# Kernel optimization log

Hardware: AMD Instinct MI355X
Metric: run time of the kernel (lower is better)

The kernel has to match this reference:

```python
"""Hybrid bidirectional encoder block (Hymba-style parallel head groups).

Each layer: sandwich RMSNorm around (a) a token-mixing sub-layer whose single
combined input projection is partitioned between a bidirectional RWKV-7 time
mixer (16 heads x 64) and a Conformer convolution module (1024 channels),
whose outputs are concatenated into one output projection, and (b) a dense
squared-ReLU MLP (4*D_MODEL).

Inputs : x_prompt (BATCH, SEQ, D_MODEL), x_sample (DEC_BATCH, DEC_SEQ, D_MODEL),
         per-layer weights stacked on a leading DEPTH axis.
Outputs: (y_prompt (BATCH, SEQ, D_MODEL), y_sample (DEC_BATCH, DEC_SEQ, D_MODEL)).
"""
import jax, jax.numpy as jnp
from jax import lax

D_MODEL = 2048
BATCH = 2
SEQ = 8192
DEPTH = 1
DEC_BATCH = 1
DEC_SEQ = 8192

D_RWKV = D_MODEL // 2
D_CONV = D_MODEL - D_RWKV
HEAD_DIM = 64
N_HEADS = D_RWKV // HEAD_DIM
DECAY_LORA = 64
AAA_LORA = 64
GATE_LORA = 160
CONV_WIDTH = 31
CONV_HALF = CONV_WIDTH // 2
D_FF = 4 * D_MODEL
RMS_EPS = 1e-6
LN_EPS = 1e-5
GN_EPS = 64e-5
L2_EPS = 1e-12
RWKV_COLS = 3 * D_RWKV + 2 * DECAY_LORA + 2 * AAA_LORA + GATE_LORA
IN_COLS = RWKV_COLS + 2 * D_CONV


def _rms(x, g):
    xf = x.astype(jnp.float32)
    y = xf * lax.rsqrt(jnp.mean(xf * xf, axis=-1, keepdims=True) + RMS_EPS)
    return (y * g.astype(jnp.float32)).astype(x.dtype)


def _centred_shift(z, mu_prev, mu_next):
    zp = jnp.pad(z, ((0, 0), (1, 0), (0, 0)))[:, :-1]
    zn = jnp.pad(z, ((0, 0), (0, 1), (0, 0)))[:, 1:]
    return z + mu_prev * (zp - z) + mu_next * (zn - z)


def _wkv_scan(r, w, k, v, kk, a, reverse):
    B, T, H, N = r.shape

    def step(S, inp):
        r_t, w_t, k_t, v_t, kk_t, a_t = inp
        sa = jnp.einsum('bhvk,bhk->bhv', S, kk_t)
        S = (S * w_t[:, :, None, :]
             - jnp.einsum('bhv,bhk->bhvk', sa, kk_t * a_t)
             + jnp.einsum('bhv,bhk->bhvk', v_t, k_t))
        y = jnp.einsum('bhvk,bhk->bhv', S, r_t)
        return S, y

    xs = tuple(jnp.swapaxes(t, 0, 1) for t in (r, w, k, v, kk, a))
    S0 = jnp.zeros((B, H, N, N), jnp.float32)
    _, y = lax.scan(step, S0, xs, reverse=reverse)
    return jnp.swapaxes(y, 0, 1)


def _heads(t):
    B, T, _ = t.shape
    return t.reshape(B, T, N_HEADS, HEAD_DIM)


def _rwkv_direction(r, k, v, kk, xw, xa, w0, w2, a0, a2, k_a, reverse):
    w_log = -jax.nn.softplus(-(w0 + jnp.tanh(xw) @ w2)) - 0.5
    w = jnp.exp(-jnp.exp(w_log))
    a = jax.nn.sigmoid(a0 + xa @ a2)
    k_mod = k * (1.0 + (a - 1.0) * k_a)
    return _wkv_scan(_heads(r), _heads(w), _heads(k_mod), _heads(v), kk, _heads(a), reverse)


def _layer(x, g_pre_mix, w_in, mu_prev, mu_next, w0_f, w2_f, w0_b, w2_b,
           a0_f, a2_f, a0_b, a2_b, g2, k_k, k_a, r_k, gn_w, gn_b,
           dw_w, dw_b, cln_w, cln_b, w_out, g_post_mix, g_pre_mlp,
           w_up, w_down, g_post_mlp):
    B, T, _ = x.shape
    h = _rms(x, g_pre_mix)
    z = h @ w_in
    z_rwkv = _centred_shift(z[..., :RWKV_COLS], mu_prev, mu_next).astype(jnp.float32)
    z_conv = z[..., RWKV_COLS:]

    o = 0
    r = z_rwkv[..., o:o + D_RWKV]; o += D_RWKV
    k = z_rwkv[..., o:o + D_RWKV]; o += D_RWKV
    v = z_rwkv[..., o:o + D_RWKV]; o += D_RWKV
    xw_f = z_rwkv[..., o:o + DECAY_LORA]; o += DECAY_LORA
    xw_b = z_rwkv[..., o:o + DECAY_LORA]; o += DECAY_LORA
    xa_f = z_rwkv[..., o:o + AAA_LORA]; o += AAA_LORA
    xa_b = z_rwkv[..., o:o + AAA_LORA]; o += AAA_LORA
    xg = z_rwkv[..., o:o + GATE_LORA]

    f32 = lambda t: t.astype(jnp.float32)
    g = jax.nn.sigmoid(xg) @ f32(g2)
    kk = _heads(k * f32(k_k))
    kk = kk / jnp.maximum(jnp.sqrt(jnp.sum(kk * kk, axis=-1, keepdims=True)), L2_EPS)

    y_f = _rwkv_direction(r, k, v, kk, xw_f, xa_f, f32(w0_f), f32(w2_f), f32(a0_f), f32(a2_f), f32(k_a), False)
    y_b = _rwkv_direction(r, k, v, kk, xw_b, xa_b, f32(w0_b), f32(w2_b), f32(a0_b), f32(a2_b), f32(k_a), True)
    y = y_f + y_b

    mu = jnp.mean(y, axis=-1, keepdims=True)
    var = jnp.mean(jnp.square(y - mu), axis=-1, keepdims=True)
    y = ((y - mu) * lax.rsqrt(var + GN_EPS)).reshape(B, T, D_RWKV) * f32(gn_w) + f32(gn_b)
    rh, kh, vh = _heads(r), _heads(k), _heads(v)
    bonus = (jnp.sum(rh * kh * f32(r_k), axis=-1, keepdims=True) * vh).reshape(B, T, D_RWKV)
    o_rwkv = ((y + bonus) * g).astype(x.dtype)

    u = z_conv[..., :D_CONV] * jax.nn.sigmoid(z_conv[..., D_CONV:])
    c = lax.conv_general_dilated(u, dw_w[:, None, :], window_strides=(1,),
                                 padding=((CONV_HALF, CONV_HALF),),
                                 dimension_numbers=('NWC', 'WIO', 'NWC'),
                                 feature_group_count=D_CONV) + dw_b
    cf = c.astype(jnp.float32)
    cm = jnp.mean(cf, axis=-1, keepdims=True)
    cv = jnp.mean(jnp.square(cf - cm), axis=-1, keepdims=True)
    cf = (cf - cm) * lax.rsqrt(cv + LN_EPS) * f32(cln_w) + f32(cln_b)
    o_conv = jax.nn.silu(cf).astype(x.dtype)

    mix = jnp.concatenate([o_rwkv, o_conv], axis=-1) @ w_out
    x = x + _rms(mix, g_post_mix)

    hm = _rms(x, g_pre_mlp)
    ff = jnp.square(jax.nn.relu(hm @ w_up)) @ w_down
    return x + _rms(ff, g_post_mlp)


def _trunk(x, weights):
    for l in range(DEPTH):
        x = _layer(x, *[p[l] for p in weights])
    return x


def setup_inputs(seed: int = 0) -> dict:
    key = jax.random.key(seed)
    ks = jax.random.split(key, 32)
    nrm = lambda k, shape, s: jax.random.normal(k, shape, jnp.float32) * s
    L = DEPTH
    return {
        "x_prompt": nrm(ks[0], (BATCH, SEQ, D_MODEL), 1.0),
        "x_sample": nrm(ks[1], (DEC_BATCH, DEC_SEQ, D_MODEL), 1.0),
        "g_pre_mix": 1.0 + nrm(ks[2], (L, D_MODEL), 0.02),
        "w_in": nrm(ks[3], (L, D_MODEL, IN_COLS), D_MODEL ** -0.5),
        "mu_prev": jax.random.uniform(ks[4], (L, RWKV_COLS), jnp.float32, 0.0, 0.5),
        "mu_next": jax.random.uniform(ks[5], (L, RWKV_COLS), jnp.float32, 0.0, 0.5),
        "w0_f": jax.random.uniform(ks[6], (L, D_RWKV), jnp.float32, -1.5, 0.5),
        "w2_f": nrm(ks[7], (L, DECAY_LORA, D_RWKV), 0.1 * DECAY_LORA ** -0.5),
        "w0_b": jax.random.uniform(ks[8], (L, D_RWKV), jnp.float32, -1.5, 0.5),
        "w2_b": nrm(ks[9], (L, DECAY_LORA, D_RWKV), 0.1 * DECAY_LORA ** -0.5),
        "a0_f": nrm(ks[10], (L, D_RWKV), 0.1),
        "a2_f": nrm(ks[11], (L, AAA_LORA, D_RWKV), 0.1 * AAA_LORA ** -0.5),
        "a0_b": nrm(ks[12], (L, D_RWKV), 0.1),
        "a2_b": nrm(ks[13], (L, AAA_LORA, D_RWKV), 0.1 * AAA_LORA ** -0.5),
        "g2": nrm(ks[14], (L, GATE_LORA, D_RWKV), GATE_LORA ** -0.5),
        "k_k": 0.85 + nrm(ks[15], (L, D_RWKV), 0.02),
        "k_a": 1.0 + nrm(ks[16], (L, D_RWKV), 0.02),
        "r_k": nrm(ks[17], (L, N_HEADS, HEAD_DIM), 0.1),
        "gn_w": 1.0 + nrm(ks[18], (L, D_RWKV), 0.02),
        "gn_b": nrm(ks[19], (L, D_RWKV), 0.01),
        "dw_w": nrm(ks[20], (L, CONV_WIDTH, D_CONV), CONV_WIDTH ** -0.5),
        "dw_b": nrm(ks[21], (L, D_CONV), 0.01),
        "cln_w": 1.0 + nrm(ks[22], (L, D_CONV), 0.02),
        "cln_b": nrm(ks[23], (L, D_CONV), 0.01),
        "w_out": nrm(ks[24], (L, D_MODEL, D_MODEL), D_MODEL ** -0.5),
        "g_post_mix": 1.0 + nrm(ks[25], (L, D_MODEL), 0.02),
        "g_pre_mlp": 1.0 + nrm(ks[26], (L, D_MODEL), 0.02),
        "w_up": nrm(ks[27], (L, D_MODEL, D_FF), D_MODEL ** -0.5),
        "w_down": nrm(ks[28], (L, D_FF, D_MODEL), D_FF ** -0.5),
        "g_post_mlp": 1.0 + nrm(ks[29], (L, D_MODEL), 0.02),
    }


def reference(x_prompt, x_sample, g_pre_mix, w_in, mu_prev, mu_next, w0_f, w2_f,
              w0_b, w2_b, a0_f, a2_f, a0_b, a2_b, g2, k_k, k_a, r_k, gn_w, gn_b,
              dw_w, dw_b, cln_w, cln_b, w_out, g_post_mix, g_pre_mlp, w_up,
              w_down, g_post_mlp):
    weights = (g_pre_mix, w_in, mu_prev, mu_next, w0_f, w2_f, w0_b, w2_b,
               a0_f, a2_f, a0_b, a2_b, g2, k_k, k_a, r_k, gn_w, gn_b,
               dw_w, dw_b, cln_w, cln_b, w_out, g_post_mix, g_pre_mlp,
               w_up, w_down, g_post_mlp)
    y_prompt = _trunk(x_prompt, weights)
    y_sample = _trunk(x_sample, weights)
    return (y_prompt, y_sample)
```

## Files before the change

kernel.hip:

```cpp
#include <hip/hip_runtime.h>
#include <hip/hip_cooperative_groups.h>
#include <cstdio>
#include <cstdint>
namespace cg = cooperative_groups;
namespace pg8 {
#define PG8_LAS __attribute__((address_space(3)))
typedef unsigned short bf16_t;
typedef short bf16x8 __attribute__((ext_vector_type(8)));
typedef float f32x4 __attribute__((ext_vector_type(4)));
typedef unsigned u32x4 __attribute__((ext_vector_type(4)));
constexpr int BM = 256, BK = 64, HALF = 128, HTB = HALF * BK * 2  , STAGE_BYTES = 8 * HTB, NXCD = 8, WGM = 8;

__host__ __device__ __forceinline__ int lds_byte(int r, int c) { const int st = (r >> 4) * 2 + (c >> 5), rr = r & 15, cc = c & 31, ob = rr * 64 + cc * 2; return st * 1024 + (ob ^ (((ob >> 9) & 1) << 5)); }
__host__ __device__ __forceinline__ void stage_rc(int b, int& R, int& C) { const int st = b / 1024, sb = b % 1024, swz = sb ^ (((sb >> 9) & 1) << 5); R = (st >> 1) * 16 + swz / 64; C = (st & 1) * 32 + (swz % 64) / 2; }
__host__ __device__ __forceinline__ int perm32(int rho) { const int n = rho >> 4, i = rho & 15; return 8 * (i >> 2) + 4 * n + (i & 3); }

struct Unit { int pm, pn; };
struct Gemm { const bf16_t* A; const bf16_t* Bt; int M, N, K; };

struct StaticOrder {
    int nM, nN, nwg, G, c;
    __host__ __device__ void init(int M, int N, int G_, int c_) { nM = M / BM; nN = N / BM; nwg = nM * nN; G = G_; c = c_; }
    __host__ __device__ bool next(int i, Unit& u) const {
        const long L = (long)i * G + c; if (L >= nwg) return false;
// ... 182 lines not shown
}
template <int CTRL> __device__ __forceinline__ float dppf(float x) { return __int_as_float(__builtin_amdgcn_update_dpp(0, __float_as_int(x), CTRL, 0xF, 0xF, true)); }
__device__ __forceinline__ float red8(float x) { x += dppf<0xB1>(x); x += dppf<0x4E>(x); x += dppf<0x141>(x); return x; }
__device__ __forceinline__ const float* xrow(const Args& a, int m) { return m < 16384 ? a.in[0] + (size_t)m * DM : a.in[1] + (size_t)(m - 16384) * DM; }

__device__ __forceinline__ void tr_item(const float* W, int ldw, int k0, int sc0, bf16* WT, int ldt, int dr0, LAS float* scr, int lane) {
#pragma unroll 8
    for (int i = 0; i < 32; ++i) { const int kk = 2 * i + (lane >> 5); scr[kk * 33 + (lane & 31)] = W[(size_t)(k0 + kk) * ldw + sc0 + (lane & 31)]; }
    LDS_WAIT(); asm volatile("" ::: "memory");
    const int c = lane & 7;
#pragma unroll
    for (int j = 0; j < 4; ++j) { const int n = (lane >> 3) + 8 * j; const LAS float* s = scr + (8 * c) * 33 + n;
        v4u o; o.x = pk2(s[0 * 33], s[1 * 33]); o.y = pk2(s[2 * 33], s[3 * 33]); o.z = pk2(s[4 * 33], s[5 * 33]); o.w = pk2(s[6 * 33], s[7 * 33]);
        *(v4u*)(WT + (size_t)(dr0 + n) * ldt + k0 + 8 * c) = o; }
    LDS_WAIT(); asm volatile("" ::: "memory");
}
__device__ __forceinline__ void rms_row_bf16(const float* xr_, const float* g, bf16* orow, int lane) {
    const f32x4* xr = (const f32x4*)xr_ + lane; const f32x4* gr = (const f32x4*)g + lane;
    f32x4 v[8]; float s = 0.f;
#pragma unroll
    for (int j = 0; j < 8; ++j) { v[j] = xr[64 * j]; s += (v[j].x * v[j].x + v[j].y * v[j].y) + (v[j].z * v[j].z + v[j].w * v[j].w); }
    const float rstd = 1.f / sqrtf(wave_sum(s) * (1.f / DM) + 1e-6f);
    v2u* o8 = (v2u*)orow + lane;
#pragma unroll
    for (int j = 0; j < 8; ++j) { const f32x4 gg = gr[64 * j]; v2u o; o.x = pk2(v[j].x * rstd * gg.x, v[j].y * rstd * gg.y); o.y = pk2(v[j].z * rstd * gg.z, v[j].w * rstd * gg.w); o8[64 * j] = o; }
}
__device__ __forceinline__ void p0_prologue(const Args& a, LAS unsigned char* lds, int gw, int NGW, int wave, int lane) {
    unsigned char* ws = a.ws;
    LAS float* scr = (LAS float*)(lds + wave * 16384);
    bf16* WIN = (bf16*)(ws + WS_WIN); bf16* WOUT = (bf16*)(ws + WS_WOUT); bf16* WUP = (bf16*)(ws + WS_WUP); bf16* WDN = (bf16*)(ws + WS_WDN);
    constexpr int I_IN = 32 * 173, I_OUT = 32 * 64, I_UP = 32 * 256, I_DN = 128 * 64, I_S = 32;
    constexpr int NITEMS = I_IN + I_OUT + I_UP + I_DN + 4 * I_S;
    for (int it = gw; it < NITEMS; it += NGW) {
        int r = it;
        if (r < I_IN) { const int kb = r / 173, nb = r % 173, sc0 = nb * 32; const int dr0 = sc0 < 3072 ? sc0 : (sc0 < 3488 ? ZC_L + (sc0 - 3072) : ZC_CA + (sc0 - 3488));
            tr_item(a.in[3], 5536, kb * 64, sc0, WIN, DM, dr0, scr, lane); continue; } r -= I_IN;
        if (r < I_OUT) { tr_item(a.in[24], DM, (r / 64) * 64, (r % 64) * 32, WOUT, DM, (r % 64) * 32, scr, lane); continue; } r -= I_OUT;
        if (r < I_UP) { tr_item(a.in[27], DFF, (r / 256) * 64, (r % 256) * 32, WUP, DM, (r % 256) * 32, scr, lane); continue; } r -= I_UP;
        if (r < I_DN) { tr_item(a.in[28], DM, (r / 64) * 64, (r % 64) * 32, WDN, DFF, (r % 64) * 32, scr, lane); continue; } r -= I_DN;
        { const int which = r / I_S, nb = r % I_S; const float* src = which == 0 ? a.in[7] : which == 1 ? a.in[9] : which == 2 ? a.in[11] : a.in[13];
          bf16* dst = (bf16*)(ws + WS_SMALL + (which == 0 ? SM_W2TF : which == 1 ? SM_W2TB : which == 2 ? SM_A2TF : SM_A2TB));
          tr_item(src, DR, 0, nb * 32, dst, 64, nb * 32, scr, lane); }
    }
    { const int gt = gw * 64 + lane, NGT = NGW * 64;
      v4u zz = {0u, 0u, 0u, 0u}; v4u* zp = (v4u*)(WIN + (size_t)5536 * DM);
      for (int i = gt; i < 96 * DM / 8; i += NGT) zp[i] = zz;
      bf16* G2T = (bf16*)(ws + WS_SMALL + SM_G2T); const float* g2 = a.in[14];
      for (int i = gt; i < 160 * 1024; i += NGT) { const int k = i >> 10, n = i & 1023; G2T[n * 160 + k] = (bf16)f2bf(g2[i]); } }
    bf16* H = (bf16*)(ws + WS_H);
    for (int m = gw; m < NTOK; m += NGW) rms_row_bf16(xrow(a, m), a.in[2], H + (size_t)m * DM, lane);
}

__device__ __forceinline__ void shift_phase(const Args& a, int gw, int NGW, int lane) {
    unsigned char* ws = a.ws;
    const bf16* Z = (const bf16*)(ws + WS_Z);
    bf16* RS = (bf16*)((unsigned char*)a.out + OUT_RS); bf16* KS = (bf16*)((unsigned char*)a.out + OUT_KS);
    bf16* VS = (bf16*)((unsigned char*)a.out + OUT_VS); bf16* KK = (bf16*)((unsigned char*)a.out + OUT_KK);
    bf16* XL = (bf16*)(ws + WS_XL); bf16* XG = (bf16*)(ws + WS_XG); float* BONUS = (float*)(ws + WS_BONUS);
    const float* mup = a.in[4]; const float* mun = a.in[5]; const float* k_k = a.in[15]; const float* r_k = a.in[17];
    const int hp2 = lane >> 5, n2 = (lane & 31) * 2;
    for (int m = gw; m < NTOK; m += NGW) {
        const int t = m & (SEQ - 1); const bool hp = t > 0, hn = t < SEQ - 1;
        const bf16* z0 = Z + (size_t)m * ZLD; const bf16* zp = z0 - ZLD; const bf16* zn = z0 + ZLD;
#pragma unroll 2
        for (int hh = 0; hh < 8; ++hh) {
            const int c = (hh * 2 + hp2) * 64 + n2;
            float s[3][2];
#pragma unroll
            for (int ar = 0; ar < 3; ++ar) { const int col = ar * 1024 + c;
                const unsigned zc = *(const unsigned*)(z0 + col); const unsigned zpv = hp ? *(const unsigned*)(zp + col) : 0u; const unsigned znv = hn ? *(const unsigned*)(zn + col) : 0u;
                const f32x2 mp = *(const f32x2*)(mup + col), mn = *(const f32x2*)(mun + col);
                const float x0 = lo2f(zc), x1 = hi2f(zc);
                s[ar][0] = x0 + mp.x * (lo2f(zpv) - x0) + mn.x * (lo2f(znv) - x0);
                s[ar][1] = x1 + mp.y * (hi2f(zpv) - x1) + mn.y * (hi2f(znv) - x1); }
            const f32x2 kkw = *(const f32x2*)(k_k + c), rkw = *(const f32x2*)(r_k + c);
            const float kr0 = s[1][0] * kkw.x, kr1 = s[1][1] * kkw.y;
            float ss = kr0 * kr0 + kr1 * kr1, bs = s[0][0] * s[1][0] * rkw.x + s[0][1] * s[1][1] * rkw.y;
#pragma unroll
            for (int o = 1; o < 32; o <<= 1) { ss += __shfl_xor(ss, o); bs += __shfl_xor(bs, o); }
            const float inv = 1.f / fmaxf(sqrtf(ss), 1e-12f);
            const size_t o = (size_t)m * DR + c;
            *(unsigned*)(RS + o) = pk2(s[0][0], s[0][1]); *(unsigned*)(KS + o) = pk2(s[1][0], s[1][1]);
            *(unsigned*)(VS + o) = pk2(s[2][0], s[2][1]); *(unsigned*)(KK + o) = pk2(kr0 * inv, kr1 * inv);
            if ((lane & 31) == 0) BONUS[m * 16 + hh * 2 + hp2] = bs;
        }
#pragma unroll
        for (int p = 0; p < 7; ++p) { const int j = p * 64 + lane;
            if (j < 416) { const int col = ZC_L + j, og = 3072 + j;
                const float x0 = lo2f(z0[col]); const float xp = hp ? lo2f(zp[col]) : 0.f; const float xn = hn ? lo2f(zn[col]) : 0.f;
                const float sv = x0 + mup[og] * (xp - x0) + mun[og] * (xn - x0);
                if (j < 128) XL[(size_t)m * 256 + j] = (bf16)f2bf(ftanh(sv));
                else if (j < 256) XL[(size_t)m * 256 + j] = (bf16)f2bf(sv);
                else XG[(size_t)m * 160 + (j - 256)] = (bf16)f2bf(fsigmoid(sv)); } }
    }
}

#define TR_STAGE(D_, N_) { const bool up_ = (lane & (D_)) != 0; _Pragma("unroll") for (int i_ = 0; i_ < (N_) / 2; ++i_) { \
    const float keep_ = up_ ? vals[i_ + (N_) / 2] : vals[i_]; const float send_ = up_ ? vals[i_] : vals[i_ + (N_) / 2]; vals[i_] = keep_ + __shfl_xor(send_, (D_)); } }
__device__ __forceinline__ void conv_phase(const Args& a, unsigned char* lds, int tid, int wave, int lane) {
    unsigned char* ws = a.ws;
    const bf16* Z = (const bf16*)(ws + WS_Z); bf16* MIXIN = (bf16*)(ws + WS_H);
    h2* utile = (h2*)lds;
    float* part = (float*)(lds + 126976);
    f32x2* stats = (f32x2*)(lds + 126976 + 2048);
    const float* dw_w = a.in[20]; const float* dw_b = a.in[21]; const float* cln_w = a.in[22]; const float* cln_b = a.in[23];
    const int cp = tid;
    for (int unit = blockIdx.x; unit < NTOK / 32; unit += gridDim.x) {
        const int m0 = unit * 32, t0 = m0 & (SEQ - 1);
        for (int idx = tid; idx < 62 * 512; idx += 512) { const int row = idx >> 9, c2 = idx & 511; const int t = t0 - 15 + row;
            h2 u = {(_Float16)0.f, (_Float16)0.f};
            if (t >= 0 && t < SEQ) { const bf16* zr = Z + (size_t)(m0 - 15 + row) * ZLD; const unsigned za = *(const unsigned*)(zr + ZC_CA + 2 * c2), zb = *(const unsigned*)(zr + ZC_CB + 2 * c2);
                u.x = (_Float16)(lo2f(za) * fsigmoid(lo2f(zb))); u.y = (_Float16)(hi2f(za) * fsigmoid(hi2f(zb))); }
            utile[idx] = u; }
        __syncthreads();
        f32x2 w[31];
#pragma unroll
        for (int j = 0; j < 31; ++j) w[j] = *(const f32x2*)(dw_w + j * 1024 + 2 * cp);
        const f32x2 bias = *(const f32x2*)(dw_b + 2 * cp);
        f32x2 out[32];
#pragma unroll
        for (int tb = 0; tb < 4; ++tb) {
            f32x2 acc[8];
#pragma unroll
            for (int o = 0; o < 8; ++o) acc[o] = bias;
#pragma unroll
            for (int jj = 0; jj < 38; ++jj) { const h2 uh = utile[(tb * 8 + jj) * 512 + cp]; const f32x2 u = {(float)uh.x, (float)uh.y};
#pragma unroll
                for (int o = 0; o < 8; ++o) { const int j = jj - o; if (j >= 0 && j < 31) acc[o] = u * w[j] + acc[o]; } }
#pragma unroll
            for (int o = 0; o < 8; ++o) out[tb * 8 + o] = acc[o];
            asm volatile("" ::: "memory");
        }
        float vals[64];
#pragma unroll
        for (int t = 0; t < 32; ++t) { vals[2 * t] = out[t].x + out[t].y; vals[2 * t + 1] = out[t].x * out[t].x + out[t].y * out[t].y; }
        TR_STAGE(32, 64) TR_STAGE(16, 32) TR_STAGE(8, 16) TR_STAGE(4, 8) TR_STAGE(2, 4) TR_STAGE(1, 2)
        part[wave * 64 + lane] = vals[0];
        __syncthreads();
        if (tid < 32) { float s = 0.f, q = 0.f;
#pragma unroll
            for (int wv = 0; wv < 8; ++wv) { s += part[wv * 64 + 2 * tid]; q += part[wv * 64 + 2 * tid + 1]; }
            const float mean = s * (1.f / 1024.f); const float var = q * (1.f / 1024.f) - mean * mean;
            stats[tid] = (f32x2){mean, 1.f / sqrtf(var + 1e-5f)}; }
        __syncthreads();
        const f32x2 lw = *(const f32x2*)(cln_w + 2 * cp), lb = *(const f32x2*)(cln_b + 2 * cp);
#pragma unroll
        for (int t = 0; t < 32; ++t) { const f32x2 st = stats[t];
            const float y0 = (out[t].x - st.x) * st.y * lw.x + lb.x, y1 = (out[t].y - st.x) * st.y * lw.y + lb.y;
            *(unsigned*)(MIXIN + (size_t)(m0 + t) * DM + DR + 2 * cp) = pk2(y0 * fsigmoid(y0), y1 * fsigmoid(y1)); }
        __syncthreads();
    }
}

constexpr int SC_LD = 68, SC_ARR = 32 * SC_LD, SC_ARR4 = SC_ARR / 4, SC_BUF = 6 * SC_ARR * 4;
struct ScanOps { f32x4 q0, q1, w0, w1, a0, a1, m0, m1, r0, r1; float vv; };
__device__ __forceinline__ void ld_ops(ScanOps& o, const float* cb, int i, int ks, int rr) {
    const f32x4* p = (const f32x4*)(cb + i * SC_LD + ks * 8);
    o.q0 = p[0]; o.q1 = p[1]; o.w0 = p[SC_ARR4]; o.w1 = p[SC_ARR4 + 1]; o.a0 = p[2 * SC_ARR4]; o.a1 = p[2 * SC_ARR4 + 1];
    o.m0 = p[3 * SC_ARR4]; o.m1 = p[3 * SC_ARR4 + 1]; o.r0 = p[4 * SC_ARR4]; o.r1 = p[4 * SC_ARR4 + 1]; o.vv = cb[5 * SC_ARR + i * SC_LD + rr];
}
__device__ __forceinline__ void scan_phase(const Args& a, unsigned char* lds, int wave, int lane) {
    if (blockIdx.x >= 192) return;
    unsigned char* ws = a.ws;
    const int scan = blockIdx.x >> 1, half = blockIdx.x & 1, dir = scan & 1, sh = scan >> 1, seq = sh >> 4, h = sh & 15;
    const size_t row0 = (size_t)seq * SEQ;
    const bf16* RS = (const bf16*)((unsigned char*)a.out + OUT_RS); const bf16* KS = (const bf16*)((unsigned char*)a.out + OUT_KS);
    const bf16* VS = (const bf16*)((unsigned char*)a.out + OUT_VS); const bf16* KK = (const bf16*)((unsigned char*)a.out + OUT_KK);
    const bf16* XL = (const bf16*)(ws + WS_XL);
    float* Y = (float*)(ws + (dir ? WS_YB : WS_YF));
    constexpr int NCH = SEQ / 32;
    const int ks = lane & 7, rr = half * 32 + (wave & 3) * 8 + (lane >> 3);
    f32x2 S0 = {0.f, 0.f}, S1 = S0, S2 = S0, S3 = S0;
    float* ybase = Y + row0 * DR + h * 64 + rr;
    const int pw = wave & 3, fr = lane & 15, fq = lane >> 4, cl = pw * 16 + fq * 4, gcol = h * 64 + cl;
    bf16x8 Bw0, Bw1, Ba0, Ba1; f32x4 w0v, a0v, kav;
    {
        const bf16* W2T = (const bf16*)(ws + WS_SMALL + (dir ? SM_W2TB : SM_W2TF)); const bf16* A2T = (const bf16*)(ws + WS_SMALL + (dir ? SM_A2TB : SM_A2TF));
        const size_t bo = (size_t)(h * 64 + pw * 16 + fr) * 64 + fq * 8;
        Bw0 = *(const bf16x8*)(W2T + bo); Bw1 = *(const bf16x8*)(W2T + bo + 32); Ba0 = *(const bf16x8*)(A2T + bo); Ba1 = *(const bf16x8*)(A2T + bo + 32);
        w0v = *(const f32x4*)((dir ? a.in[8] : a.in[6]) + gcol); a0v = *(const f32x4*)((dir ? a.in[12] : a.in[10]) + gcol); kav = *(const f32x4*)(a.in[16] + gcol);
    }
    for (int c = 0; c <= NCH; ++c) {
        if (wave >= 4) {
            if (c < NCH) {
                float* cb = (float*)(lds + (c & 1) * SC_BUF);
#pragma unroll
                for (int mt = 0; mt < 2; ++mt) {
                    const int i = mt * 16 + fr, step = c * 32 + i, t = dir ? (SEQ - 1 - step) : step; const size_t m = row0 + t;
                    const bf16* xl = XL + m * 256 + dir * 64 + fq * 8;
                    const bf16x8 At0 = *(const bf16x8*)(xl), At1 = *(const bf16x8*)(xl + 32), Aa0 = *(const bf16x8*)(xl + 128), Aa1 = *(const bf16x8*)(xl + 160);
                    const size_t go = m * DR + gcol;
                    const v2u r4 = *(const v2u*)(RS + go), k4 = *(const v2u*)(KS + go), v4 = *(const v2u*)(VS + go), q4 = *(const v2u*)(KK + go);
                    f32x4 aw = {0.f, 0.f, 0.f, 0.f}, aa = aw;
                    aw = __builtin_amdgcn_mfma_f32_16x16x32_bf16(Bw0, At0, aw, 0, 0, 0); aw = __builtin_amdgcn_mfma_f32_16x16x32_bf16(Bw1, At1, aw, 0, 0, 0);
                    aa = __builtin_amdgcn_mfma_f32_16x16x32_bf16(Ba0, Aa0, aa, 0, 0, 0); aa = __builtin_amdgcn_mfma_f32_16x16x32_bf16(Ba1, Aa1, aa, 0, 0, 0);
                    const f32x4 rv = {lo2f(r4.x), hi2f(r4.x), lo2f(r4.y), hi2f(r4.y)}, kv = {lo2f(k4.x), hi2f(k4.x), lo2f(k4.y), hi2f(k4.y)};
                    const f32x4 vv = {lo2f(v4.x), hi2f(v4.x), lo2f(v4.y), hi2f(v4.y)}, qv = {lo2f(q4.x), hi2f(q4.x), lo2f(q4.y), hi2f(q4.y)};
                    f32x4 wv, av;
#pragma unroll
                    for (int j = 0; j < 4; ++j) { const float sg = fsigmoid(w0v[j] + aw[j]); wv[j] = __builtin_amdgcn_exp2f(-0.87500596f * sg); av[j] = fsigmoid(a0v[j] + aa[j]); }
                    const f32x4 kav4 = qv * av, kmv = kv * (1.f + (av - 1.f) * kav);
                    f32x4* dst = (f32x4*)(cb + i * SC_LD + cl);
                    dst[0] = qv; dst[SC_ARR4] = wv; dst[2 * SC_ARR4] = kav4; dst[3 * SC_ARR4] = kmv; dst[4 * SC_ARR4] = rv; dst[5 * SC_ARR4] = vv;
                }
            }
        } else if (c > 0) {
            const float* cb = (const float*)(lds + ((c - 1) & 1) * SC_BUF);
            const int cbase = (c - 1) * 32;
            ScanOps o[2]; ld_ops(o[0], cb, 0, ks, rr);
#pragma unroll
            for (int g = 0; g < 4; ++g) {
                float ysel = 0.f;
#pragma unroll
                for (int j = 0; j < 8; ++j) {
                    const int i = g * 8 + j;
                    if (i + 1 < 32) ld_ops(o[(i + 1) & 1], cb, i + 1, ks, rr);
                    const ScanOps& x = o[i & 1];
                    f32x2 acc = S0 * x.q0.xy, acc2 = S1 * x.q0.zw; acc = S2 * x.q1.xy + acc; acc2 = S3 * x.q1.zw + acc2; acc = acc + acc2;
                    const float sa = red8(acc.x + acc.y);
                    const f32x2 sav = {sa, sa}, vv2 = {x.vv, x.vv};
                    S0 = S0 * x.w0.xy + (vv2 * x.m0.xy - sav * x.a0.xy); S1 = S1 * x.w0.zw + (vv2 * x.m0.zw - sav * x.a0.zw);
                    S2 = S2 * x.w1.xy + (vv2 * x.m1.xy - sav * x.a1.xy); S3 = S3 * x.w1.zw + (vv2 * x.m1.zw - sav * x.a1.zw);
                    f32x2 yq = S0 * x.r0.xy, yq2 = S1 * x.r0.zw; yq = S2 * x.r1.xy + yq; yq2 = S3 * x.r1.zw + yq2; yq = yq + yq2;
                    const float y = red8(yq.x + yq.y);
                    ysel = (ks == j) ? y : ysel;
                }
                const int step = cbase + g * 8 + ks, t = dir ? (SEQ - 1 - step) : step;
                ybase[(size_t)t * DR] = ysel;
            }
        }
        __syncthreads();
    }
}

__device__ __forceinline__ void post_phase(const Args& a, int wave, int lane) {
    unsigned char* ws = a.ws;
    const bf16* XG = (const bf16*)(ws + WS_XG); const bf16* G2T = (const bf16*)(ws + WS_SMALL + SM_G2T);
    const float* YF = (const float*)(ws + WS_YF); const float* YB = (const float*)(ws + WS_YB); const float* BONUS = (const float*)(ws + WS_BONUS);
    const bf16* VS = (const bf16*)((unsigned char*)a.out + OUT_VS); bf16* MIXIN = (bf16*)(ws + WS_H);
    const float* gn_w = a.in[18]; const float* gn_b = a.in[19];
    const int fr = lane & 15, fq = lane >> 4, n0 = wave * 128;
    for (int unit = blockIdx.x; unit < NTOK / 32; unit += gridDim.x) {
        const int m0 = unit * 32;
        f32x4 acc[2][8];
#pragma unroll
        for (int mt = 0; mt < 2; ++mt)
#pragma unroll
            for (int nt = 0; nt < 8; ++nt) acc[mt][nt] = (f32x4){0.f, 0.f, 0.f, 0.f};
#pragma unroll
        for (int kq = 0; kq < 5; ++kq) {
            bf16x8 A[2];
#pragma unroll
            for (int mt = 0; mt < 2; ++mt) A[mt] = *(const bf16x8*)(XG + (size_t)(m0 + mt * 16 + fr) * 160 + kq * 32 + fq * 8);
#pragma unroll
            for (int nt = 0; nt < 8; ++nt) { const bf16x8 B = *(const bf16x8*)(G2T + (size_t)(n0 + nt * 16 + fr) * 160 + kq * 32 + fq * 8);
#pragma unroll
                for (int mt = 0; mt < 2; ++mt) acc[mt][nt] = __builtin_amdgcn_mfma_f32_16x16x32_bf16(B, A[mt], acc[mt][nt], 0, 0, 0); }
        }
#pragma unroll
        for (int mt = 0; mt < 2; ++mt) { const size_t m = (size_t)(m0 + mt * 16 + fr);
#pragma unroll
            for (int hh = 0; hh < 2; ++hh) { const int hd = wave * 2 + hh;
                f32x4 y[4]; float s = 0.f;
#pragma unroll
                for (int q = 0; q < 4; ++q) { const size_t o = m * DR + n0 + (hh * 4 + q) * 16 + fq * 4; y[q] = *(const f32x4*)(YF + o) + *(const f32x4*)(YB + o); s += (y[q].x + y[q].y) + (y[q].z + y[q].w); }
                s += __shfl_xor(s, 16); s += __shfl_xor(s, 32);
                const float mean = s * (1.f / 64.f); float ss = 0.f;
#pragma unroll
                for (int q = 0; q < 4; ++q) { y[q] = y[q] - mean; ss += (y[q].x * y[q].x + y[q].y * y[q].y) + (y[q].z * y[q].z + y[q].w * y[q].w); }
                ss += __shfl_xor(ss, 16); ss += __shfl_xor(ss, 32);
                const float rstd = 1.f / sqrtf(ss * (1.f / 64.f) + 64e-5f); const float bs = BONUS[m * 16 + hd];
#pragma unroll
                for (int q = 0; q < 4; ++q) { const int c = n0 + (hh * 4 + q) * 16 + fq * 4; const f32x4 gw4 = *(const f32x4*)(gn_w + c), gb4 = *(const f32x4*)(gn_b + c);
                    const v2u v4 = *(const v2u*)(VS + m * DR + c); const f32x4 vv = {lo2f(v4.x), hi2f(v4.x), lo2f(v4.y), hi2f(v4.y)};
                    const f32x4 o = (y[q] * rstd * gw4 + gb4 + bs * vv) * acc[mt][hh * 4 + q];
                    v2u ov; ov.x = pk2(o.x, o.y); ov.y = pk2(o.z, o.w); *(v2u*)(MIXIN + m * DM + c) = ov; }
            }
        }
    }
}

__device__ __forceinline__ void mid_rows(const Args& a, int gw, int NGW, int lane) {
    unsigned char* ws = a.ws; const bf16* MIX = (const bf16*)(ws + WS_MIX); bf16* H = (bf16*)(ws + WS_H);
    const f32x4* g1 = (const f32x4*)a.in[25] + lane; const f32x4* g2 = (const f32x4*)a.in[26] + lane;
    for (int m = gw; m < NTOK; m += NGW) {
        const v2u* mr = (const v2u*)(MIX + (size_t)m * DM) + lane; const f32x4* xr = (const f32x4*)xrow(a, m) + lane;
        f32x4 v[8]; float s = 0.f;
#pragma unroll
        for (int j = 0; j < 8; ++j) { const v2u u = mr[64 * j]; v[j] = (f32x4){lo2f(u.x), hi2f(u.x), lo2f(u.y), hi2f(u.y)}; s += (v[j].x * v[j].x + v[j].y * v[j].y) + (v[j].z * v[j].z + v[j].w * v[j].w); }
        const float rstd = 1.f / sqrtf(wave_sum(s) * (1.f / DM) + 1e-6f); float s1 = 0.f;
        f32x4* orow = (f32x4*)(a.out + (size_t)m * DM) + lane;
#pragma unroll
        for (int j = 0; j < 8; ++j) { v[j] = xr[64 * j] + v[j] * rstd * g1[64 * j]; orow[64 * j] = v[j]; s1 += (v[j].x * v[j].x + v[j].y * v[j].y) + (v[j].z * v[j].z + v[j].w * v[j].w); }
        const float rstd1 = 1.f / sqrtf(wave_sum(s1) * (1.f / DM) + 1e-6f);
        v2u* hr = (v2u*)(H + (size_t)m * DM) + lane;
#pragma unroll
        for (int j = 0; j < 8; ++j) { const f32x4 gg = g2[64 * j]; v2u o; o.x = pk2(v[j].x * rstd1 * gg.x, v[j].y * rstd1 * gg.y); o.y = pk2(v[j].z * rstd1 * gg.z, v[j].w * rstd1 * gg.w); hr[64 * j] = o; }
    }
}
__device__ __forceinline__ void final_rows(const Args& a, int gw, int NGW, int lane) {
    unsigned char* ws = a.ws; const bf16* FF = (const bf16*)(ws + WS_FF);
    const f32x4* g1 = (const f32x4*)a.in[29] + lane;
    for (int m = gw; m < NTOK; m += NGW) {
        const v2u* mr = (const v2u*)(FF + (size_t)m * DM) + lane;
        f32x4 v[8]; float s = 0.f;
#pragma unroll
        for (int j = 0; j < 8; ++j) { const v2u u = mr[64 * j]; v[j] = (f32x4){lo2f(u.x), hi2f(u.x), lo2f(u.y), hi2f(u.y)}; s += (v[j].x * v[j].x + v[j].y * v[j].y) + (v[j].z * v[j].z + v[j].w * v[j].w); }
        const float rstd = 1.f / sqrtf(wave_sum(s) * (1.f / DM) + 1e-6f);
        f32x4* orow = (f32x4*)(a.out + (size_t)m * DM) + lane;
#pragma unroll
        for (int j = 0; j < 8; ++j) orow[64 * j] = orow[64 * j] + v[j] * rstd * g1[64 * j];
    }
}

typedef GAS unsigned gu32;
#define XB_TMO      128
#define XB_XCNT(j)  (256  + 64 * (j))
#define XB_XSUB(j)  (1280 + 64 * (j))
#define XB_XGEN(j)  (2304 + 64 * (j))
#define XB_TOP      3328
#define XB_TOPGEN   3392
#define XCD_BAR_WORDS 3456
#define XB_SPIN_CAP (1u << 18)

__device__ __forceinline__ unsigned xb_ld(unsigned* p)              { return __hip_atomic_load(p, __ATOMIC_RELAXED, __HIP_MEMORY_SCOPE_AGENT); }
__device__ __forceinline__ unsigned xb_add(unsigned* p, unsigned v) { return __hip_atomic_fetch_add(p, v, __ATOMIC_RELAXED, __HIP_MEMORY_SCOPE_AGENT); }
__device__ __forceinline__ unsigned xb_xcc_id() { return (unsigned)__builtin_amdgcn_s_getreg((3 << 11) | 20) & 0xFu; }
#define XB_SPIN(cond, bar) do { unsigned _sp = 0; while (cond) { __builtin_amdgcn_s_sleep(1); \
    if ((++_sp & 255u) == 0u) { if (xb_ld(&(bar)[XB_TMO])) break; if (_sp > XB_SPIN_CAP) { atomicAdd(&(bar)[XB_TMO], 1u); break; } } } } while (0)

struct XcdBarrier {
    unsigned* bar; unsigned x;
    volatile LAS unsigned* st;
};

__device__ __forceinline__ XcdBarrier xcd_barrier_post(unsigned* bar, volatile LAS unsigned* st) {
    XcdBarrier b; b.bar = bar; b.x = xb_xcc_id(); b.st = st;
    if (threadIdx.x == 0) (void)xb_add(&bar[XB_XCNT(b.x)], 1u);
    return b;
}
__device__ __forceinline__ void xcd_barrier_complete(unsigned* bar, unsigned x, unsigned& nloc, unsigned& nx) {
    const unsigned G = gridDim.x * gridDim.y * gridDim.z;
    unsigned sum, cnt, mine, sp = 0u;
    for (;;) {
        sum = 0u; cnt = 0u; mine = 0u;
#pragma unroll
        for (unsigned j = 0; j < 16; ++j) { const unsigned c = xb_ld(&bar[XB_XCNT(j)]); sum += c; cnt += (c > 0u) ? 1u : 0u; mine = (j == x) ? c : mine; }
        if (sum == G) break;
        __builtin_amdgcn_s_sleep(1);
        if ((++sp & 255u) == 0u) { if (xb_ld(&bar[XB_TMO])) break; if (sp > XB_SPIN_CAP) { atomicAdd(&bar[XB_TMO], 1u); break; } }
    }
    nloc = mine > 0u ? mine : 1u; nx = cnt > 0u ? cnt : 1u;
}

__device__ __forceinline__ void xcd_barrier(const XcdBarrier& b) {
    asm volatile("s_waitcnt vmcnt(0)" ::: "memory");
    __syncthreads();
    if (threadIdx.x == 0) {
        unsigned* bar = b.bar;
        __builtin_amdgcn_s_waitcnt(0);
        unsigned nloc = b.st[0], nx = b.st[1];
        if (nloc == 0u) { xcd_barrier_complete(bar, b.x, nloc, nx); b.st[0] = nloc; b.st[1] = nx; }
        const unsigned old = xb_add(&bar[XB_XSUB(b.x)], 1u);
        const unsigned gen = old / nloc;
        if (old + 1u == (gen + 1u) * nloc) {
            __builtin_amdgcn_fence(__ATOMIC_RELEASE, "agent");
            asm volatile("s_waitcnt vmcnt(0)" ::: "memory");
            const unsigned og = xb_add(&bar[XB_TOP], 1u);
            const unsigned tg = og / nx;
            if (og + 1u == (tg + 1u) * nx) xb_add(&bar[XB_TOPGEN], 1u);
            else XB_SPIN(xb_ld(&bar[XB_TOPGEN]) == tg, bar);
            __builtin_amdgcn_fence(__ATOMIC_ACQUIRE, "agent");
            xb_add(&bar[XB_XGEN(b.x)], 1u);
            asm volatile("s_waitcnt vmcnt(0)" ::: "memory");
        } else {
            XB_SPIN(xb_ld(&bar[XB_XGEN(b.x)]) == gen, bar);
            __builtin_amdgcn_fence(__ATOMIC_ACQUIRE, "agent");
            asm volatile("s_waitcnt vmcnt(0)" ::: "memory");
        }
    }
    __syncthreads();
}
// ... 102 lines not shown
```

Before: 3.940 ms.

## Fold per-step decay into chunk-cumulative rescaling of scan operands

Within each 32-step chunk the producer waves compute a prefix sum of the log-decay with DPP adds plus a cross-group shuffle. They pre-scale q, a, k and r by exp2 of the cumulative decay, so the serial scan no longer multiplies the state by w every step; the state is rescaled once per chunk by the total decay. This removes one multiply per state element from the latency-bound inner recurrence and one LDS operand array, at the cost of extra exp2 work in the producer and a risk of overflow or precision loss when exponentials of cumulative decay grow over 32 steps.

```diff
diff --git a/kernel.hip b/kernel.hip
--- a/kernel.hip
+++ b/kernel.hip
@@ -358,12 +358,12 @@
     }
 }
 
-constexpr int SC_LD = 68, SC_ARR = 32 * SC_LD, SC_ARR4 = SC_ARR / 4, SC_BUF = 6 * SC_ARR * 4;
-struct ScanOps { f32x4 q0, q1, w0, w1, a0, a1, m0, m1, r0, r1; float vv; };
+constexpr int SC_LD = 68, SC_ARR = 32 * SC_LD, SC_ARR4 = SC_ARR / 4, SC_BUF = (5 * SC_ARR + SC_LD) * 4;
+struct ScanOps { f32x4 q0, q1, a0, a1, m0, m1, r0, r1; float vv; };
 __device__ __forceinline__ void ld_ops(ScanOps& o, const float* cb, int i, int ks, int rr) {
     const f32x4* p = (const f32x4*)(cb + i * SC_LD + ks * 8);
-    o.q0 = p[0]; o.q1 = p[1]; o.w0 = p[SC_ARR4]; o.w1 = p[SC_ARR4 + 1]; o.a0 = p[2 * SC_ARR4]; o.a1 = p[2 * SC_ARR4 + 1];
-    o.m0 = p[3 * SC_ARR4]; o.m1 = p[3 * SC_ARR4 + 1]; o.r0 = p[4 * SC_ARR4]; o.r1 = p[4 * SC_ARR4 + 1]; o.vv = cb[5 * SC_ARR + i * SC_LD + rr];
+    o.q0 = p[0]; o.q1 = p[1]; o.a0 = p[SC_ARR4]; o.a1 = p[SC_ARR4 + 1]; o.m0 = p[2 * SC_ARR4]; o.m1 = p[2 * SC_ARR4 + 1]; o.r0 = p[3 * SC_ARR4]; o.r1 = p[3 * SC_ARR4 + 1];
+    o.vv = cb[4 * SC_ARR + i * SC_LD + rr];
 }
 __device__ __forceinline__ void scan_phase(const Args& a, unsigned char* lds, int wave, int lane) {
     if (blockIdx.x >= 192) return;
@@ -390,6 +390,7 @@
         if (wave >= 4) {
             if (c < NCH) {
                 float* cb = (float*)(lds + (c & 1) * SC_BUF);
+                f32x4 off = {0.f, 0.f, 0.f, 0.f};
 #pragma unroll
                 for (int mt = 0; mt < 2; ++mt) {
                     const int i = mt * 16 + fr, step = c * 32 + i, t = dir ? (SEQ - 1 - step) : step; const size_t m = row0 + t;
@@ -402,12 +403,21 @@
                     aa = __builtin_amdgcn_mfma_f32_16x16x32_bf16(Ba0, Aa0, aa, 0, 0, 0); aa = __builtin_amdgcn_mfma_f32_16x16x32_bf16(Ba1, Aa1, aa, 0, 0, 0);
                     const f32x4 rv = {lo2f(r4.x), hi2f(r4.x), lo2f(r4.y), hi2f(r4.y)}, kv = {lo2f(k4.x), hi2f(k4.x), lo2f(k4.y), hi2f(k4.y)};
                     const f32x4 vv = {lo2f(v4.x), hi2f(v4.x), lo2f(v4.y), hi2f(v4.y)}, qv = {lo2f(q4.x), hi2f(q4.x), lo2f(q4.y), hi2f(q4.y)};
-                    f32x4 wv, av;
-#pragma unroll
-                    for (int j = 0; j < 4; ++j) { const float sg = fsigmoid(w0v[j] + aw[j]); wv[j] = __builtin_amdgcn_exp2f(-0.87500596f * sg); av[j] = fsigmoid(a0v[j] + aa[j]); }
-                    const f32x4 kav4 = qv * av, kmv = kv * (1.f + (av - 1.f) * kav);
+                    f32x4 lw, cum, av, pm1, pin, pp;
+#pragma unroll
+                    for (int j = 0; j < 4; ++j) {
+                        lw[j] = -0.87500596f * fsigmoid(w0v[j] + aw[j]); av[j] = fsigmoid(a0v[j] + aa[j]);
+                        float x = lw[j]; x += dppf<0x111>(x); x += dppf<0x112>(x); x += dppf<0x114>(x); x += dppf<0x118>(x);
+                        cum[j] = x + off[j];
+                        pm1[j] = __builtin_amdgcn_exp2f(cum[j] - lw[j]); pin[j] = __builtin_amdgcn_exp2f(-cum[j]); pp[j] = __builtin_amdgcn_exp2f(cum[j]);
+                    }
+                    if (mt == 0) {
+#pragma unroll
+                        for (int j = 0; j < 4; ++j) off[j] = __shfl(cum[j], (lane & 48) | 15);
+                    }
                     f32x4* dst = (f32x4*)(cb + i * SC_LD + cl);
-                    dst[0] = qv; dst[SC_ARR4] = wv; dst[2 * SC_ARR4] = kav4; dst[3 * SC_ARR4] = kmv; dst[4 * SC_ARR4] = rv; dst[5 * SC_ARR4] = vv;
+                    dst[0] = qv * pm1; dst[SC_ARR4] = qv * av * pin; dst[2 * SC_ARR4] = kv * (1.f + (av - 1.f) * kav) * pin; dst[3 * SC_ARR4] = rv * pp; dst[4 * SC_ARR4] = vv;
+                    if (i == 31) *(f32x4*)(cb + 5 * SC_ARR + cl) = pp;
                 }
             }
         } else if (c > 0) {
@@ -425,8 +435,8 @@
                     f32x2 acc = S0 * x.q0.xy, acc2 = S1 * x.q0.zw; acc = S2 * x.q1.xy + acc; acc2 = S3 * x.q1.zw + acc2; acc = acc + acc2;
                     const float sa = red8(acc.x + acc.y);
                     const f32x2 sav = {sa, sa}, vv2 = {x.vv, x.vv};
-                    S0 = S0 * x.w0.xy + (vv2 * x.m0.xy - sav * x.a0.xy); S1 = S1 * x.w0.zw + (vv2 * x.m0.zw - sav * x.a0.zw);
-                    S2 = S2 * x.w1.xy + (vv2 * x.m1.xy - sav * x.a1.xy); S3 = S3 * x.w1.zw + (vv2 * x.m1.zw - sav * x.a1.zw);
+                    S0 = vv2 * x.m0.xy + S0; S1 = vv2 * x.m0.zw + S1; S2 = vv2 * x.m1.xy + S2; S3 = vv2 * x.m1.zw + S3;
+                    S0 = S0 - sav * x.a0.xy; S1 = S1 - sav * x.a0.zw; S2 = S2 - sav * x.a1.xy; S3 = S3 - sav * x.a1.zw;
                     f32x2 yq = S0 * x.r0.xy, yq2 = S1 * x.r0.zw; yq = S2 * x.r1.xy + yq; yq2 = S3 * x.r1.zw + yq2; yq = yq + yq2;
                     const float y = red8(yq.x + yq.y);
                     ysel = (ks == j) ? y : ysel;
@@ -434,6 +444,9 @@
                 const int step = cbase + g * 8 + ks, t = dir ? (SEQ - 1 - step) : step;
                 ybase[(size_t)t * DR] = ysel;
             }
+            const f32x4* pe = (const f32x4*)(cb + 5 * SC_ARR + ks * 8);
+            const f32x4 pe0 = pe[0], pe1 = pe[1];
+            S0 = S0 * pe0.xy; S1 = S1 * pe0.zw; S2 = S2 * pe1.xy; S3 = S3 * pe1.zw;
         }
         __syncthreads();
     }
```

Result: faster. 3.790 ms (-3.8%).
